# Optimization experiments

Measured on AMD Instinct MI355X. Metric: run time of the kernel, lower is better.

The kernel has to match this reference:

```python
"""Hybrid bidirectional encoder layer (Hymba-style parallel head groups): a short gated centred convolution group and a bidirectional RWKV-7 time-mixing group share one combined input projection and one output projection. Each layer uses DeepNorm post-normalisation.

Inputs:  x_prompt (BATCH, SEQ, D_MODEL), x_sample (DEC_BATCH, DEC_SEQ, D_MODEL), then the shared weights.
Outputs: (y_prompt (BATCH, SEQ, D_MODEL), y_sample (DEC_BATCH, DEC_SEQ, D_MODEL)).
"""
import jax, jax.numpy as jnp
from jax import lax

D_MODEL = 1024
BATCH = 8
SEQ = 2048
DEPTH = 1
DEC_BATCH = 2
DEC_SEQ = 16384

EXPAND = 2
D_MIX = EXPAND * D_MODEL
D_CONV = D_MIX // 2
D_RWKV = D_MIX - D_CONV
HEAD_DIM = 64
N_HEADS = D_RWKV // HEAD_DIM
CONV_WIDTH = 3
R_DECAY = 64
R_ICLR = 64
N_DIRS = 2
N_CONV_IN = 4 * D_CONV
N_RWKV_IN = 4 * D_RWKV + N_DIRS * R_DECAY + N_DIRS * R_ICLR
N_IN = N_CONV_IN + N_RWKV_IN
LN_EPS = 1e-5
LNX_EPS = 64e-5
DN_ALPHA = (2.0 * DEPTH) ** 0.25
DN_BETA = (8.0 * DEPTH) ** -0.25


def layer_norm(x, g, b, eps=LN_EPS):
    xf = x.astype(jnp.float32)
    mu = jnp.mean(xf, -1, keepdims=True)
    var = jnp.mean(jnp.square(xf - mu), -1, keepdims=True)
    return ((xf - mu) * lax.rsqrt(var + eps) * g.astype(jnp.float32) + b.astype(jnp.float32)).astype(x.dtype)


def shift_prev(u):
    return jnp.pad(u, ((0, 0), (1, 0), (0, 0)))[:, :-1]


def shift_next(u):
    return jnp.pad(u, ((0, 0), (0, 1), (0, 0)))[:, 1:]


def short_conv_branch(u, conv_w, conv_b):
    h, bg, cg, z = jnp.split(u, 4, axis=-1)
    p = cg * h
    q = conv_w[0] * shift_prev(p) + conv_w[1] * p + conv_w[2] * shift_next(p) + conv_b
    return bg * q * jax.nn.silu(z)


def rwkv7_scan(r, w, k, v, kk, a):
    xs = tuple(jnp.moveaxis(t, 2, 0) for t in (r, w, k, v, kk, a))
    d, b, _, h, n = r.shape

    def step(S, inp):
        r_t, w_t, k_t, v_t, kk_t, a_t = inp
        sa = jnp.einsum('dbhvk,dbhk->dbhv', S, kk_t)
        S = (S * w_t[..., None, :]
             - sa[..., :, None] * (kk_t * a_t)[..., None, :]
             + v_t[..., :, None] * k_t[..., None, :])
        return S, jnp.einsum('dbhvk,dbhk->dbhv', S, r_t)

    S0 = jnp.zeros((d, b, h, n, n), jnp.float32)
    _, ys = lax.scan(step, S0, xs)
    return jnp.moveaxis(ys, 0, 2)


def rwkv7_branch(u, mu, w0, w_up, a0, a_up, k_k, k_a, r_k, lnx_g, lnx_b):
    out_dtype = u.dtype
    u = u.astype(jnp.float32)
    B, T, _ = u.shape
    c = 0.5 * (shift_prev(u) + shift_next(u))
    m = u + mu.astype(jnp.float32) * (c - u)
    r, k, v, z, lw, la = jnp.split(
        m, [D_RWKV, 2 * D_RWKV, 3 * D_RWKV, 4 * D_RWKV, 4 * D_RWKV + N_DIRS * R_DECAY], axis=-1)
    lw = lw.reshape(B, T, N_DIRS, R_DECAY)
    la = la.reshape(B, T, N_DIRS, R_ICLR)
    wlog = -jax.nn.softplus(-(w0.astype(jnp.float32)
                              + jnp.einsum('btdr,drc->btdc', jnp.tanh(lw), w_up.astype(jnp.float32)))) - 0.5
    decay = jnp.exp(-jnp.exp(wlog))
    a = jax.nn.sigmoid(a0.astype(jnp.float32) + jnp.einsum('btdr,drc->btdc', la, a_up.astype(jnp.float32)))
    kk = (k * k_k.astype(jnp.float32)).reshape(B, T, N_HEADS, HEAD_DIM)
    kk = kk / jnp.maximum(jnp.sqrt(jnp.sum(kk * kk, -1, keepdims=True)), 1e-12)
    kd = k[:, :, None, :] * (1.0 + (a - 1.0) * k_a.astype(jnp.float32))

    def dir_stack(t):
        t = jnp.moveaxis(t, 2, 0).reshape(N_DIRS, B, T, N_HEADS, HEAD_DIM)
        return jnp.stack([t[0], t[1, :, ::-1]])

    def shared(t):
        return jnp.broadcast_to(t.reshape(B, T, 1, -1), (B, T, N_DIRS, t.shape[-1] if t.ndim == 3 else -1))

    kk_flat = kk.reshape(B, T, D_RWKV)
    ys = rwkv7_scan(dir_stack(shared(r)), dir_stack(decay), dir_stack(kd),
                    dir_stack(shared(v)), dir_stack(shared(kk_flat)), dir_stack(a))
    y = ys[0] + ys[1, :, ::-1]
    mean = jnp.mean(y, -1, keepdims=True)
    var = jnp.mean(jnp.square(y - mean), -1, keepdims=True)
    yn = (y - mean) * lax.rsqrt(var + LNX_EPS)
    yn = yn * lnx_g.astype(jnp.float32).reshape(N_HEADS, HEAD_DIM) + lnx_b.astype(jnp.float32).reshape(N_HEADS, HEAD_DIM)
    rh = r.reshape(B, T, N_HEADS, HEAD_DIM)
    kbar = (0.5 * (kd[:, :, 0] + kd[:, :, 1])).reshape(B, T, N_HEADS, HEAD_DIM)
    vh = v.reshape(B, T, N_HEADS, HEAD_DIM)
    bonus = jnp.sum(rh * kbar * r_k.astype(jnp.float32), -1, keepdims=True) * vh
    out = (yn + bonus).reshape(B, T, D_RWKV) * jax.nn.silu(z)
    return out.astype(out_dtype)


def encoder_layer(x, w_in, conv_w, conv_b, shift_mu, w0, w_up, a0, a_up, k_k, k_a, r_k,
                  lnx_g, lnx_b, w_out, ln_g, ln_b):
    u = jnp.einsum('btd,dn->btn', x, w_in)
    y_conv = short_conv_branch(u[..., :N_CONV_IN], conv_w, conv_b)
    y_rwkv = rwkv7_branch(u[..., N_CONV_IN:], shift_mu, w0, w_up, a0, a_up, k_k, k_a, r_k, lnx_g, lnx_b)
    y = jnp.einsum('btm,md->btd', jnp.concatenate([y_conv, y_rwkv], -1), w_out)
    return layer_norm(DN_ALPHA * x + y, ln_g, ln_b)


def trunk(x, emb_ln_g, emb_ln_b, w_in, conv_w, conv_b, shift_mu, w0, w_up, a0, a_up, k_k, k_a, r_k,
          lnx_g, lnx_b, w_out, ln_g, ln_b):
    x = layer_norm(x, emb_ln_g, emb_ln_b)
    for l in range(DEPTH):
        x = encoder_layer(x, w_in[l], conv_w[l], conv_b[l], shift_mu[l], w0[l], w_up[l], a0[l], a_up[l],
                          k_k[l], k_a[l], r_k[l], lnx_g[l], lnx_b[l], w_out[l], ln_g[l], ln_b[l])
    return x


def setup_inputs(seed: int = 0) -> dict:
    key = jax.random.key(seed)
    ks = jax.random.split(key, 20)
    nrm = jax.random.normal
    L = DEPTH
    f32 = jnp.float32
    return {
        "x_prompt": nrm(ks[0], (BATCH, SEQ, D_MODEL), f32),
        "x_sample": nrm(ks[1], (DEC_BATCH, DEC_SEQ, D_MODEL), f32),
        "emb_ln_g": 1.0 + 0.02 * nrm(ks[2], (D_MODEL,), f32),
        "emb_ln_b": 0.02 * nrm(ks[3], (D_MODEL,), f32),
        "w_in": nrm(ks[4], (L, D_MODEL, N_IN), f32) * D_MODEL ** -0.5,
        "conv_w": nrm(ks[5], (L, CONV_WIDTH, D_CONV), f32) * CONV_WIDTH ** -0.5,
        "conv_b": 0.02 * nrm(ks[6], (L, D_CONV), f32),
        "shift_mu": jax.random.uniform(ks[7], (L, N_RWKV_IN), f32, 0.0, 1.0),
        "w0": jax.random.uniform(ks[8], (L, N_DIRS, D_RWKV), f32, -6.5, -1.5),
        "w_up": nrm(ks[9], (L, N_DIRS, R_DECAY, D_RWKV), f32) * 0.1 * R_DECAY ** -0.5,
        "a0": 0.1 * nrm(ks[10], (L, N_DIRS, D_RWKV), f32),
        "a_up": nrm(ks[11], (L, N_DIRS, R_ICLR, D_RWKV), f32) * R_ICLR ** -0.5,
        "k_k": 0.85 + 0.02 * nrm(ks[12], (L, D_RWKV), f32),
        "k_a": 1.0 + 0.02 * nrm(ks[13], (L, D_RWKV), f32),
        "r_k": 0.1 * nrm(ks[14], (L, N_HEADS, HEAD_DIM), f32),
        "lnx_g": 1.0 + 0.02 * nrm(ks[15], (L, D_RWKV), f32),
        "lnx_b": 0.02 * nrm(ks[16], (L, D_RWKV), f32),
        "w_out": nrm(ks[17], (L, D_MIX, D_MODEL), f32) * (D_MIX ** -0.5) * DN_BETA,
        "ln_g": 1.0 + 0.02 * nrm(ks[18], (L, D_MODEL), f32),
        "ln_b": 0.02 * nrm(ks[19], (L, D_MODEL), f32),
    }


def reference(x_prompt, x_sample, emb_ln_g, emb_ln_b, w_in, conv_w, conv_b, shift_mu, w0, w_up, a0, a_up,
              k_k, k_a, r_k, lnx_g, lnx_b, w_out, ln_g, ln_b):
    y_prompt = trunk(x_prompt, emb_ln_g, emb_ln_b, w_in, conv_w, conv_b, shift_mu, w0, w_up, a0, a_up,
                     k_k, k_a, r_k, lnx_g, lnx_b, w_out, ln_g, ln_b)
    y_sample = trunk(x_sample, emb_ln_g, emb_ln_b, w_in, conv_w, conv_b, shift_mu, w0, w_up, a0, a_up,
                     k_k, k_a, r_k, lnx_g, lnx_b, w_out, ln_g, ln_b)
    return (y_prompt, y_sample)
```

## Files before the change

### kernel.hip

```cpp
#include <hip/hip_runtime.h>
#include <hip/hip_cooperative_groups.h>
#include <cstdio>
#include <cstdint>
namespace cg = cooperative_groups;
namespace pg8 {
#define PG8_LAS __attribute__((address_space(3)))
typedef unsigned short bf16_t;
typedef short bf16x8 __attribute__((ext_vector_type(8)));
typedef float f32x4 __attribute__((ext_vector_type(4)));
typedef unsigned u32x4 __attribute__((ext_vector_type(4)));
constexpr int BM = 256, BK = 64, HALF = 128, HTB = HALF * BK * 2  , STAGE_BYTES = 8 * HTB, NXCD = 8, WGM = 4;

__host__ __device__ __forceinline__ int lds_byte(int r, int c) { const int st = (r >> 4) * 2 + (c >> 5), rr = r & 15, cc = c & 31, ob = rr * 64 + cc * 2; return st * 1024 + (ob ^ (((ob >> 9) & 1) << 5)); }
__host__ __device__ __forceinline__ void stage_rc(int b, int& R, int& C) { const int st = b / 1024, sb = b % 1024, swz = sb ^ (((sb >> 9) & 1) << 5); R = (st >> 1) * 16 + swz / 64; C = (st & 1) * 32 + (swz % 64) / 2; }
__host__ __device__ __forceinline__ int perm32(int rho) { const int n = rho >> 4, i = rho & 15; return 8 * (i >> 2) + 4 * n + (i & 3); }

struct Unit { int pm, pn; };
struct Gemm { const bf16_t* A; const bf16_t* Bt; int M, N, K; };

struct StaticOrder {
    int nM, nN, nwg, G, c;
    __host__ __device__ void init(int M, int N, int G_, int c_) { nM = M / BM; nN = N / BM; nwg = nM * nN; G = G_; c = c_; }
    __host__ __device__ bool next(int i, Unit& u) const {
        const long L = (long)i * G + c; if (L >= nwg) return false;
// ... 60 lines not shown
    for (;;) {
        const bool has_next = S.next(ui + 1, nxt);
        const char* nA = has_next ? (const char*)g.A + (size_t)nxt.pm * tstep : cA; const char* nB = has_next ? (const char*)g.Bt + (size_t)nxt.pn * tstep : cB;
        for (int t = 0; t < nt; t += 2) {
            const bool last = (t == nt - 2);
            const char* a1 = cA + (size_t)(t + 1) * kstep;
            const char* a2 = last ? nA : cA + (size_t)(t + 2) * kstep; const char* b2 = last ? nB : cB + (size_t)(t + 2) * kstep;
            const char* a3 = a2 + kstep; const char* b3 = b2 + kstep;
            if (last && has_next) S.a_ready(nxt);
            if constexpr (SP2) {
            PG8_LDB(B0, 0, 0); PG8_LDB(B1, 0, 1); PG8_SCHED; PG8_LDA(At, 0, 0); PG8_STAGE(PG8_SA(1, 1), a1 + hstep, voffA);
            PG8_WAIT_V(8); PG8_WAIT_L(0); PG8_BAR; PG8_MMA(0, 0, At, B0); PG8_MMA(0, 1, At, B1); PG8_BAR; PG8_SCHED;
            PG8_LDA(At, 0, 1); PG8_STAGE(PG8_SB(0, 0), b2, voffB); PG8_STAGE(PG8_SB(0, 1), b2 + hstep, voffB); PG8_STAGE(PG8_SA(0, 0), a2, voffA);
            PG8_WAIT_V(8); PG8_WAIT_L(0); PG8_BAR; PG8_MMA(1, 0, At, B0); PG8_MMA(1, 1, At, B1); PG8_BAR; PG8_SCHED;
            PG8_LDB(B0, 1, 0); PG8_LDB(B1, 1, 1); PG8_SCHED; PG8_LDA(At, 1, 0); PG8_STAGE(PG8_SA(0, 1), a2 + hstep, voffA);
            PG8_WAIT_V(8); PG8_WAIT_L(0); PG8_BAR; PG8_MMA(0, 0, At, B0); PG8_MMA(0, 1, At, B1); PG8_BAR; PG8_SCHED;
            PG8_LDA(At, 1, 1); PG8_STAGE(PG8_SB(1, 0), b3, voffB); PG8_STAGE(PG8_SB(1, 1), b3 + hstep, voffB); PG8_STAGE(PG8_SA(1, 0), a3, voffA);
            PG8_WAIT_V(8); PG8_WAIT_L(0); PG8_BAR; PG8_MMA(1, 0, At, B0); PG8_MMA(1, 1, At, B1); PG8_BAR; PG8_SCHED;
            } else {
            PG8_LDB(B0, 0, 0); PG8_SCHED; PG8_LDA(At, 0, 0); PG8_STAGE(PG8_SA(1, 1), a1 + hstep, voffA);
            PG8_WAIT_L(8); PG8_BAR; PG8_WAIT_L(0); PG8_MMA(0, 0, At, B0); PG8_BAR; PG8_SCHED;
            PG8_LDB(B1, 0, 1); PG8_STAGE(PG8_SB(0, 0), b2, voffB);
            PG8_BAR; PG8_WAIT_L(0); PG8_MMA(0, 1, At, B1); PG8_BAR;
            PG8_LDA(At, 0, 1); PG8_STAGE(PG8_SA(0, 0), a2, voffA);
            PG8_BAR; PG8_WAIT_L(0); PG8_MMA(1, 0, At, B0); PG8_BAR; PG8_SCHED;
            PG8_STAGE(PG8_SB(0, 1), b2 + hstep, voffB);
            PG8_WAIT_V(6); PG8_BAR; PG8_MMA(1, 1, At, B1); PG8_BAR;
            PG8_LDB(B0, 1, 0); PG8_SCHED; PG8_LDA(At, 1, 0); PG8_STAGE(PG8_SA(0, 1), a2 + hstep, voffA);
            PG8_WAIT_L(8); PG8_BAR; PG8_WAIT_L(0); PG8_MMA(0, 0, At, B0); PG8_BAR; PG8_SCHED;
            PG8_LDB(B1, 1, 1); PG8_STAGE(PG8_SB(1, 0), b3, voffB);
            PG8_BAR; PG8_WAIT_L(0); PG8_MMA(0, 1, At, B1); PG8_BAR;
            PG8_LDA(At, 1, 1); PG8_STAGE(PG8_SA(1, 0), a3, voffA);
            PG8_BAR; PG8_WAIT_L(0); PG8_MMA(1, 0, At, B0); PG8_BAR; PG8_SCHED;
            PG8_STAGE(PG8_SB(1, 1), b3 + hstep, voffB);
            PG8_WAIT_V(6); PG8_BAR; PG8_MMA(1, 1, At, B1); PG8_BAR;
            }
        }
        if constexpr (ALIGN_EPI) { if (wr == 0) PG8_BAR; }
        if constexpr (!Epi::AFTER_DRAIN) { E(acc, cur, wr, wc, fr, fq); S.done(cur); }
        if (!has_next) break;
#pragma unroll
        for (int a = 0; a < 2; ++a)
#pragma unroll
            for (int b = 0; b < 2; ++b)
#pragma unroll
                for (int m = 0; m < 4; ++m)
#pragma unroll
                    for (int n = 0; n < 2; ++n) acc[a][b][m][n] = (f32x4){0.f, 0.f, 0.f, 0.f};
        cur = nxt; cA = nA; cB = nB; ++ui;
        if constexpr (ALIGN_EPI) { if (wr == 1) PG8_BAR; }
    }
    PG8_WAIT_V(0);
    if constexpr (!ALIGN_EPI) { if (wr == 0) PG8_BAR; }
    PG8_BAR;
    if constexpr (Epi::AFTER_DRAIN) { E.fused(acc, cur, wr, wc, fr, fq, lds, wid, lane); S.done(cur); }
#undef PG8_SA
#undef PG8_SB
#undef PG8_STAGE
#undef PG8_LDA
#undef PG8_LDB
#undef PG8_MMA
#undef PG8_WAIT_V
#undef PG8_WAIT_L
#undef PG8_BAR
#undef PG8_SCHED
}
}

typedef unsigned short bf16_t;
typedef float f32x4 __attribute__((ext_vector_type(4)));
typedef unsigned u32x4 __attribute__((ext_vector_type(4)));
typedef unsigned u32x2 __attribute__((ext_vector_type(2)));

constexpr int D = 1024, NIN = 8448, DR = 1024, UW = 6400  , URW = 2048  ;
constexpr int SLAB = 16384, NTOK = 49152;
constexpr float DN_ALPHA = 1.189207115002721f;
constexpr size_t WS_WIN = 0;
constexpr size_t WS_WOUT = WS_WIN + (size_t)NIN * D * 2;
constexpr size_t WS_STATS = WS_WOUT + (size_t)D * 2048 * 2;
constexpr size_t WS_XN = WS_STATS + (size_t)NTOK * 2 * 4;
constexpr size_t WS_U = WS_XN + (size_t)SLAB * D * 2;
constexpr size_t WS_YS = WS_U + (size_t)SLAB * UW * 2;
constexpr size_t WS_BON = WS_YS + (size_t)2 * SLAB * DR * 4;
constexpr size_t WS_YMIX = WS_BON + (size_t)2 * SLAB * 16 * 4;
constexpr size_t WS_TMP = WS_YS;
constexpr size_t WS_PQ = WS_YMIX;
constexpr size_t WS_SST = WS_YMIX + (size_t)SLAB * 2048 * 2;
constexpr size_t WS_BAR = WS_SST + (size_t)2048 * 4096 * 4;
constexpr size_t WS_END = WS_BAR + 16384;
static_assert(WS_END <= (size_t)512 * 1024 * 1024, "ws map");
constexpr int LDS_BYTES = 147456;

struct Params { const float* in[20]; float* out; unsigned char* ws; };
typedef const Params __attribute__((address_space(4)))* KP;
#define KP_FRESH(p) asm volatile("" : "+s"(p))
__device__ __forceinline__ int hw_tid(int wid0) { int l; asm volatile("v_mbcnt_lo_u32_b32 %0, -1, 0\n\tv_mbcnt_hi_u32_b32 %0, -1, %0" : "=v"(l)); return wid0 * 64 + l; }
enum { I_XP = 0, I_XS, I_EG, I_EB, I_WIN, I_CW, I_CB, I_MU, I_W0, I_WUP, I_A0, I_AUP, I_KK, I_KA, I_RK, I_LXG, I_LXB, I_WOUT, I_LG, I_LB };

__device__ __forceinline__ float bf2f(unsigned short h) { return __uint_as_float((unsigned)h << 16); }
__device__ __forceinline__ unsigned f2bf(float f) { unsigned u = __float_as_uint(f); return (u + 0x7fffu + ((u >> 16) & 1u)) >> 16; }
__device__ __forceinline__ unsigned pk2(float lo, float hi) { return f2bf(lo) | (f2bf(hi) << 16); }
typedef __bf16 bf16x2e_t __attribute__((ext_vector_type(2)));
typedef float f32x2e __attribute__((ext_vector_type(2)));
__device__ __forceinline__ unsigned cvtpk_(float lo, float hi) { f32x2e v = {lo, hi}; bf16x2e_t b = __builtin_convertvector(v, bf16x2e_t); return __builtin_bit_cast(unsigned, b); }
__device__ __forceinline__ float shx(float v, int lane, int o) { return __int_as_float(__builtin_amdgcn_ds_bpermute((lane ^ o) << 2, __float_as_int(v))); }
__device__ __forceinline__ float wsum(float v, int lane) {
#pragma unroll
    for (int o = 32; o; o >>= 1) v += shx(v, lane, o);
    return v;
}
__device__ __forceinline__ float sigmoidf_(float x) { return 1.f / (1.f + __expf(-x)); }
__device__ __forceinline__ float siluf_(float x) { return x * sigmoidf_(x); }
__device__ __forceinline__ float rl(float v, int l) { return __int_as_float(__builtin_amdgcn_readlane(__float_as_int(v), l)); }

__device__ __forceinline__ void slab_info(int s, int& tok0, int& nseq, int& T) { if (s == 0) { tok0 = 0; nseq = 8; T = 2048; } else { tok0 = SLAB * s; nseq = 1; T = 16384; } }
__device__ __forceinline__ const float* slab_x(KP p, int s) { return s == 0 ? p->in[I_XP] : p->in[I_XS] + (size_t)(s - 1) * SLAB * D; }

__device__ __forceinline__ int orig_col(int jv) {
    if (jv >= 4096) return jv;
    const int pn = jv >> 8, bj = (jv >> 7) & 1, wc = (jv >> 5) & 3, fq = (jv >> 3) & 3, n = (jv >> 2) & 1, j = jv & 3;
    return (2 * bj + n) * 1024 + 64 * pn + 16 * wc + 4 * fq + j;
}

__device__ void phase_weights(KP p, int wid0) {
    KP_FRESH(p);
    int gt = blockIdx.x * 512 + hw_tid(wid0); asm volatile("" : "+v"(gt)); const int nt = gridDim.x * 512;
    bf16_t* win = (bf16_t*)(p->ws + WS_WIN); bf16_t* wout = (bf16_t*)(p->ws + WS_WOUT);
    const float* w_in = p->in[I_WIN]; const float* w_out = p->in[I_WOUT];
    for (int idx = gt; idx < NIN * 128; idx += nt) {
        const int jv = idx % NIN, kg = idx / NIN, oc = orig_col(jv);
        float v[8];
#pragma unroll
        for (int i = 0; i < 8; ++i) v[i] = w_in[(size_t)(kg * 8 + i) * NIN + oc];
        u32x4 w; w.x = pk2(v[0], v[1]); w.y = pk2(v[2], v[3]); w.z = pk2(v[4], v[5]); w.w = pk2(v[6], v[7]);
        *(u32x4*)(win + (size_t)jv * D + kg * 8) = w;
    }
    for (int idx = gt; idx < D * 256; idx += nt) {
        const int n = idx % D, kg = idx / D;
        float v[8];
#pragma unroll
        for (int i = 0; i < 8; ++i) v[i] = w_out[(size_t)(kg * 8 + i) * D + n];
        u32x4 w; w.x = pk2(v[0], v[1]); w.y = pk2(v[2], v[3]); w.z = pk2(v[4], v[5]); w.w = pk2(v[6], v[7]);
        *(u32x4*)(wout + (size_t)n * 2048 + kg * 8) = w;
    }
}

__device__ __forceinline__ bf16_t* xn_buf(KP p, int s) { return s == 1 ? (bf16_t*)(p->out + (size_t)2 * SLAB * D) : (bf16_t*)(p->ws + WS_XN); }
__device__ __forceinline__ void phase_ln(KP p, int s, int wid0, int wg0) {
    KP_FRESH(p);
    int tid_ = hw_tid(wid0); asm volatile("" : "+v"(tid_)); int lane = tid_ & 63; const int gw = ((int)blockIdx.x - wg0) * 8 + (tid_ >> 6), nw = ((int)gridDim.x - wg0) * 8;
    const float* x = slab_x(p, s); bf16_t* xn = xn_buf(p, s); float* stats = (float*)(p->ws + WS_STATS) + (size_t)s * SLAB * 2;
    const float4* g4 = (const float4*)p->in[I_EG]; const float4* b4 = (const float4*)p->in[I_EB];
    for (int gi = gw; gi < SLAB / 4; gi += nw) {
        const int r0 = gi * 4;
        asm volatile("" : "+v"(lane));
        float4 v[4][4];
#pragma unroll
        for (int k = 0; k < 4; ++k)
#pragma unroll
            for (int i = 0; i < 4; ++i) v[k][i] = ((const float4*)(x + (size_t)(r0 + k) * D))[lane + 64 * i];
#pragma unroll
        for (int k = 0; k < 4; ++k) {
            const int r = r0 + k;
            float sum = 0.f;
#pragma unroll
            for (int i = 0; i < 4; ++i) sum += v[k][i].x + v[k][i].y + v[k][i].z + v[k][i].w;
            const float mean = wsum(sum, lane) * (1.f / 1024.f);
            float sq = 0.f;
#pragma unroll
            for (int i = 0; i < 4; ++i) { float a = v[k][i].x - mean, b = v[k][i].y - mean, c = v[k][i].z - mean, d = v[k][i].w - mean; sq += a * a + b * b + c * c + d * d; }
            const float rstd = rsqrtf(wsum(sq, lane) * (1.f / 1024.f) + 1e-5f);
            if (lane == 0) { stats[r * 2] = mean; stats[r * 2 + 1] = rstd; }
#pragma unroll
            for (int i = 0; i < 4; ++i) {
                const float4 g = g4[lane + 64 * i], b = b4[lane + 64 * i];
                u32x2 w; w.x = cvtpk_((v[k][i].x - mean) * rstd * g.x + b.x, (v[k][i].y - mean) * rstd * g.y + b.y);
                w.y = cvtpk_((v[k][i].z - mean) * rstd * g.z + b.z, (v[k][i].w - mean) * rstd * g.w + b.w);
                *(u32x2*)(xn + (size_t)r * D + (lane + 64 * i) * 4) = w;
            }
        }
    }
}

struct EpiU {
    static constexpr bool PERM = true, AFTER_DRAIN = false;
    bf16_t* U; bf16_t* TMP; const float* mu;
    __device__ __forceinline__ void operator()(const f32x4 (&acc)[2][2][4][2], const pg8::Unit& u, int wr, int wc, int fr, int fq) const {
        const int row0 = u.pm * 256 + wr * 64 + fr;
        if (u.pn < 16) {
            const int ch0 = 64 * u.pn + 16 * wc + 4 * fq;
#pragma unroll
            for (int ai = 0; ai < 2; ++ai)
#pragma unroll
                for (int m = 0; m < 4; ++m) {
                    bf16_t* rowp = U + (size_t)(row0 + ai * 128 + m * 16) * UW + ch0;
                    const f32x4 h = acc[ai][0][m][0], B = acc[ai][0][m][1], C = acc[ai][1][m][0], z = acc[ai][1][m][1];
                    float pp[4], gg[4];
#pragma unroll
                    for (int j = 0; j < 4; ++j) { pp[j] = C[j] * h[j]; gg[j] = B[j] * siluf_(z[j]); }
                    u32x2 w0; w0.x = pk2(pp[0], pp[1]); w0.y = pk2(pp[2], pp[3]);
                    u32x2 w1; w1.x = pk2(gg[0], gg[1]); w1.y = pk2(gg[2], gg[3]);
                    *(u32x2*)rowp = w0; *(u32x2*)(rowp + 1024) = w1;
                }
        } else {
            const int col0 = 256 * (u.pn - 16) + 32 * wc + 8 * fq; const bool zt = (u.pn >= 28) && (u.pn < 32);
            if (zt) {
#pragma unroll
                for (int ai = 0; ai < 2; ++ai)
#pragma unroll
                    for (int m = 0; m < 4; ++m) {
                        bf16_t* rowp = U + (size_t)(row0 + ai * 128 + m * 16) * UW + URW + col0;
#pragma unroll
                        for (int bj = 0; bj < 2; ++bj) {
                            const f32x4 v0 = acc[ai][bj][m][0], v1 = acc[ai][bj][m][1];
                            u32x4 w; w.x = pk2(v0[0], v0[1]); w.y = pk2(v0[2], v0[3]); w.z = pk2(v1[0], v1[1]); w.w = pk2(v1[2], v1[3]);
                            *(u32x4*)(rowp + bj * 128) = w;
                        }
                    }
            } else {
#define EPI_DPP(old_, src_, ctrl_) __int_as_float(__builtin_amdgcn_update_dpp(__float_as_int(old_), __float_as_int(src_), ctrl_, 0xf, 0xf, false))
#pragma unroll
                for (int ai = 0; ai < 2; ++ai)
#pragma unroll
                    for (int bj = 0; bj < 2; ++bj) {
                        const int cb = col0 + bj * 128;
                        const f32x4 mu0 = *(const f32x4*)(mu + cb), mu1 = *(const f32x4*)(mu + cb + 4);
                        const bool th = (u.pn == 32) && (bj == 0);
                        const int blk = 4 * u.pm + 2 * ai + wr;
#pragma unroll
                        for (int m = 0; m < 4; ++m) {
                            u32x4 wv;
#pragma unroll
                            for (int n = 0; n < 2; ++n) {
                                const f32x4 cur = acc[ai][bj][m][n], mun = n ? mu1 : mu0;
                                f32x4 o;
#pragma unroll
                                for (int j = 0; j < 4; ++j) {
                                    const float po = (m > 0) ? EPI_DPP(0.f, acc[ai][bj][m > 0 ? m - 1 : 0][n][j], 0x121) : 0.f;
                                    const float no = (m < 3) ? EPI_DPP(0.f, acc[ai][bj][m < 3 ? m + 1 : 3][n][j], 0x12F) : 0.f;
                                    const float pv = EPI_DPP(po, cur[j], 0x111), nx = EPI_DPP(no, cur[j], 0x101);
                                    float v = cur[j] + mun[j] * (0.5f * (pv + nx) - cur[j]);
                                    if (th) v = 1.f - 2.f * __builtin_amdgcn_rcpf(1.f + __builtin_amdgcn_exp2f(2.88539008f * v));
                                    o[j] = v;
                                }
                                if (n == 0) { wv.x = pk2(o[0], o[1]); wv.y = pk2(o[2], o[3]); } else { wv.z = pk2(o[0], o[1]); wv.w = pk2(o[2], o[3]); }
                            }
                            *(u32x4*)(U + (size_t)(row0 + ai * 128 + m * 16) * UW + URW + cb) = wv;
                            if ((m == 0 && fr < 2) || (m == 3 && fr >= 14)) {
                                const int w4 = (m == 0) ? fr : fr - 12;
                                const f32x4 v0 = acc[ai][bj][m][0], v1 = acc[ai][bj][m][1];
                                u32x4 w; w.x = pk2(v0[0], v0[1]); w.y = pk2(v0[2], v0[3]); w.z = pk2(v1[0], v1[1]); w.w = pk2(v1[2], v1[3]);
                                *(u32x4*)(TMP + ((size_t)blk * 4 + w4) * 4352 + cb) = w;
                            }
                        }
                    }
#undef EPI_DPP
            }
        }
    }
};

struct EpiOut {
    static constexpr bool PERM = true, AFTER_DRAIN = false;
    float* out; const float* x; const float* stats; const float* eg; const float* eb;
    __device__ __forceinline__ void operator()(const f32x4 (&acc)[2][2][4][2], const pg8::Unit& u, int wr, int wc, int fr, int fq) const {
        const int row0 = u.pm * 256 + wr * 64 + fr, col0 = u.pn * 256 + wc * 32 + 8 * fq;
#pragma unroll
        for (int ai = 0; ai < 2; ++ai)
#pragma unroll
            for (int m = 0; m < 4; ++m) {
                const int row = row0 + ai * 128 + m * 16;
                const float mean = stats[row * 2], rstd = stats[row * 2 + 1];
#pragma unroll
                for (int bj = 0; bj < 2; ++bj)
#pragma unroll
                    for (int n = 0; n < 2; ++n) {
                        const int c = col0 + bj * 128 + 4 * n;
                        const float4 xv = *(const float4*)(x + (size_t)row * D + c), g = *(const float4*)(eg + c), b = *(const float4*)(eb + c);
                        const f32x4 a = acc[ai][bj][m][n];
                        float4 o;
                        o.x = DN_ALPHA * ((xv.x - mean) * rstd * g.x + b.x) + a[0]; o.y = DN_ALPHA * ((xv.y - mean) * rstd * g.y + b.y) + a[1];
                        o.z = DN_ALPHA * ((xv.z - mean) * rstd * g.z + b.z) + a[2]; o.w = DN_ALPHA * ((xv.w - mean) * rstd * g.w + b.w) + a[3];
                        *(float4*)(out + (size_t)row * D + c) = o;
                    }
            }
    }
// ... 338 lines not shown
            bf16x8 bh[2], bl[2];
            split_frag(S[0], S[1], bh[0], bl[0]); split_frag(S[2], S[3], bh[1], bl[1]);
#pragma unroll
            for (int mt = 0; mt < 4; ++mt) {
                f32x4 acc = qv[mt];
#pragma unroll
                for (int ks = 0; ks < 2; ++ks) { acc = MFMA16(ah[mt][ks], bh[ks], acc); acc = MFMA16(ah[mt][ks], bl[ks], acc); }
                S[mt] = acc;
            }
        }
    }
}

__device__ void phase_combine(KP p, int s, int wid0) {
    KP_FRESH(p);
    int tid_ = hw_tid(wid0); asm volatile("" : "+v"(tid_));
    const int lane = tid_ & 63, wid = tid_ >> 6, fr = lane & 15, q = lane >> 4;
    int tok0, nseq, T; slab_info(s, tok0, nseq, T);
    const int lgseg = (s == 0) ? 3 : 6, nseg = 1 << lgseg, nwork = nseq * 32 * 4;
    const float* PQ = (const float*)(p->ws + WS_PQ); float* SST = (float*)(p->ws + WS_SST);
    for (int wk = blockIdx.x * 8 + wid; wk < nwork; wk += gridDim.x * 8) {
        const int nt = wk & 3, chain = wk >> 2;
        f32x4 S[4];
#pragma unroll
        for (int mt = 0; mt < 4; ++mt) S[mt] = (f32x4){0.f, 0.f, 0.f, 0.f};
        struct CStep { bf16x8 ah[4][2]; f32x4 q[4]; };
#define CMB_LOAD(c, gg) do { const int g_ = (gg) < nseg - 1 ? (gg) : nseg - 2; const unsigned char* b_ = (const unsigned char*)(PQ + ((size_t)chain * nseg + g_) * 8192); \
        _Pragma("unroll") for (int mt = 0; mt < 4; ++mt) { (c).q[mt] = *(const f32x4*)(b_ + 16384 + ((mt * 4 + nt) * 64 + lane) * 16); \
            _Pragma("unroll") for (int ks = 0; ks < 2; ++ks) (c).ah[mt][ks] = *(const bf16x8*)(b_ + (((mt * 2 + ks) * 2 + 0) * 64 + lane) * 16); } } while (0)
        CStep c0, c1, c2;
        CMB_LOAD(c0, 0); CMB_LOAD(c1, 1); CMB_LOAD(c2, 2);
        for (int g = 0; g < nseg; ++g) {
            const size_t item = (size_t)chain * nseg + g;
#pragma unroll
            for (int mt = 0; mt < 4; ++mt) *(f32x4*)(SST + item * 4096 + ((mt * 4 + nt) * 64 + lane) * 4) = S[mt];
            if (g == nseg - 1) break;
            const CStep cc = c0; c0 = c1; c1 = c2;
            CMB_LOAD(c2, g + 3);
            bf16x8 bh[2], bl[2];
            split_frag(S[0], S[1], bh[0], bl[0]); split_frag(S[2], S[3], bh[1], bl[1]);
#pragma unroll
            for (int mt = 0; mt < 4; ++mt) {
                f32x4 acc = cc.q[mt];
#pragma unroll
                for (int ks = 0; ks < 2; ++ks) { acc = MFMA16(cc.ah[mt][ks], bh[ks], acc); acc = MFMA16(cc.ah[mt][ks], bl[ks], acc); }
                S[mt] = acc;
            }
        }
#undef CMB_LOAD
    }
}

DI void unpack8(u32x4 w, float (&f)[8]) { f[0] = lo16(w.x); f[1] = hi16(w.x); f[2] = lo16(w.y); f[3] = hi16(w.y); f[4] = lo16(w.z); f[5] = hi16(w.z); f[6] = lo16(w.w); f[7] = hi16(w.w); }
__device__ void phase_shift(KP p, int s, int wid0) {
    KP_FRESH(p);
    int tid_ = hw_tid(wid0); asm volatile("" : "+v"(tid_));
    int tok0, nseq, T; slab_info(s, tok0, nseq, T);
    const bf16_t* SB = (const bf16_t*)(p->ws + WS_TMP); bf16_t* U = (bf16_t*)(p->ws + WS_U);
    const float* mu = p->in[I_MU];
    const int gt = blockIdx.x * 512 + tid_, nt = gridDim.x * 512;
    for (int unit = gt; unit < 416 * 512; unit += nt) {
        const int cg0 = unit % 416, cg = cg0 < 384 ? cg0 : cg0 + 128, be = unit / 416, blk = be >> 1, e = be & 1, c0 = cg * 8;
        const int r = blk * 64 + (e ? 63 : 0), t = r & (T - 1);
        const bool tanh_cols = (c0 >= 4096) && (c0 < 4096 + 128);
        const bf16_t* sb = SB + (size_t)blk * 4 * 4352 + c0;
        float prev[8], cur[8], nxt[8], m[8];
        { const f32x4 a = *(const f32x4*)(mu + c0), b = *(const f32x4*)(mu + c0 + 4); m[0] = a[0]; m[1] = a[1]; m[2] = a[2]; m[3] = a[3]; m[4] = b[0]; m[5] = b[1]; m[6] = b[2]; m[7] = b[3]; }
        if (e == 0) {
            if (t > 0) unpack8(*(const u32x4*)(sb - 4352), prev); else { for (int k = 0; k < 8; ++k) prev[k] = 0.f; }
            unpack8(*(const u32x4*)sb, cur); unpack8(*(const u32x4*)(sb + 4352), nxt);
        } else {
            unpack8(*(const u32x4*)(sb + 2 * 4352), prev); unpack8(*(const u32x4*)(sb + 3 * 4352), cur);
            if (t < T - 1) unpack8(*(const u32x4*)(sb + 4 * 4352), nxt); else { for (int k = 0; k < 8; ++k) nxt[k] = 0.f; }
        }
        float o[8];
#pragma unroll
        for (int k = 0; k < 8; ++k) {
            float v = cur[k] + m[k] * (0.5f * (prev[k] + nxt[k]) - cur[k]);
            if (tanh_cols) v = 1.f - 2.f * __builtin_amdgcn_rcpf(1.f + __expf(2.f * v));
            o[k] = v;
        }
        *(u32x4*)(U + (size_t)r * UW + URW + c0) = (u32x4){cvtpk(o[0], o[1]), cvtpk(o[2], o[3]), cvtpk(o[4], o[5]), cvtpk(o[6], o[7])};
    }
}

__device__ void phase_post(KP p, int s, int wid0) {
    KP_FRESH(p);
    int tid_ = hw_tid(wid0); asm volatile("" : "+v"(tid_));
    const int lane = tid_ & 63, gw = blockIdx.x * 8 + (tid_ >> 6), nw = gridDim.x * 8;
    int tok0, nseq, T; slab_info(s, tok0, nseq, T);
    const bf16_t* U = (const bf16_t*)(p->ws + WS_U);
    const bf16_t* YS = (const bf16_t*)(p->ws + WS_YS); const float* BON = (const float*)(p->ws + WS_BON);
    bf16_t* ymix = (bf16_t*)(p->ws + WS_YMIX);
    for (int unit = gw; unit < (SLAB / 16) * 2; unit += nw) {
        const int half = unit & 1, r0 = (unit >> 1) * 16, c0 = half * 512 + lane * 8, h = c0 >> 6;
        float cw0[8], cw1[8], cw2[8], cbv[8], lg[8], lb[8];
        {
            const float* cw = p->in[I_CW]; const float* cb = p->in[I_CB]; const float* g = p->in[I_LXG]; const float* b = p->in[I_LXB];
#pragma unroll
            for (int e = 0; e < 8; ++e) { cw0[e] = cw[c0 + e]; cw1[e] = cw[1024 + c0 + e]; cw2[e] = cw[2048 + c0 + e]; cbv[e] = cb[c0 + e]; lg[e] = g[c0 + e]; lb[e] = b[c0 + e]; }
        }
        const int t0 = r0 & (T - 1);
        const bf16_t* up = U + (size_t)r0 * UW + c0;
        float pprev[8], pcur[8], pnxt[8], zprev[8], zcur[8], znxt[8], muz[8];
        if (t0 > 0) { unpack8(*(const u32x4*)(up - UW), pprev); unpack8(*(const u32x4*)(up - UW + URW + 3072), zprev); } else { for (int e = 0; e < 8; ++e) { pprev[e] = 0.f; zprev[e] = 0.f; } }
        unpack8(*(const u32x4*)up, pcur); unpack8(*(const u32x4*)(up + URW + 3072), zcur);
        { const float* mu = p->in[I_MU];
#pragma unroll
          for (int e = 0; e < 8; ++e) muz[e] = mu[3072 + c0 + e]; }
        for (int ib = 0; ib < 16; ib += 4) {
            u32x4 rp[4], rg[4], rv[4], rz[4], ry0[4], ry1[4]; float bonv[4];
#pragma unroll
            for (int r = 0; r < 4; ++r) {
                const int i = ib + r, row = r0 + i;
                const bf16_t* ur = up + (size_t)i * UW;
                rp[r] = (t0 + i < T - 1) ? *(const u32x4*)(ur + UW) : (u32x4){0u, 0u, 0u, 0u};
                rz[r] = (t0 + i < T - 1) ? *(const u32x4*)(ur + UW + URW + 3072) : (u32x4){0u, 0u, 0u, 0u};
                rg[r] = *(const u32x4*)(ur + 1024); rv[r] = *(const u32x4*)(ur + URW + 2048);
                ry0[r] = *(const u32x4*)(YS + (size_t)row * DR + c0); ry1[r] = *(const u32x4*)(YS + ((size_t)SLAB + row) * DR + c0);
                bonv[r] = BON[(size_t)row * 16 + h] + BON[((size_t)SLAB + row) * 16 + h];
            }
#pragma unroll
            for (int r = 0; r < 4; ++r) {
                const int row = r0 + ib + r;
                float gg[8], vv[8], zz[8], y[8], y1[8];
                unpack8(rp[r], pnxt); unpack8(rg[r], gg); unpack8(rv[r], vv); unpack8(rz[r], znxt); unpack8(ry0[r], y); unpack8(ry1[r], y1);
#pragma unroll
                for (int e = 0; e < 8; ++e) { zz[e] = zcur[e] + muz[e] * (0.5f * (zprev[e] + znxt[e]) - zcur[e]); zprev[e] = zcur[e]; zcur[e] = znxt[e]; }
                const float bon = bonv[r];
#pragma unroll
                for (int e = 0; e < 8; ++e) y[e] += y1[e];
                float sum = 0.f;
#pragma unroll
                for (int e = 0; e < 8; ++e) sum += y[e];
                sum += shx(sum, lane, 1); sum += shx(sum, lane, 2); sum += shx(sum, lane, 4);
                const float mean = sum * (1.f / 64.f);
                float sq = 0.f;
#pragma unroll
                for (int e = 0; e < 8; ++e) { const float dl = y[e] - mean; sq += dl * dl; }
                sq += shx(sq, lane, 1); sq += shx(sq, lane, 2); sq += shx(sq, lane, 4);
                const float rstd = rsqrtf(sq * (1.f / 64.f) + 64e-5f);
                float oc[8], orw[8];
#pragma unroll
                for (int e = 0; e < 8; ++e) {
                    oc[e] = gg[e] * (cw0[e] * pprev[e] + cw1[e] * pcur[e] + cw2[e] * pnxt[e] + cbv[e]);
                    orw[e] = ((y[e] - mean) * rstd * lg[e] + lb[e] + bon * vv[e]) * (zz[e] * fsig(zz[e]));
                    pprev[e] = pcur[e]; pcur[e] = pnxt[e];
                }
                *(u32x4*)(ymix + (size_t)row * 2048 + c0) = (u32x4){cvtpk(oc[0], oc[1]), cvtpk(oc[2], oc[3]), cvtpk(oc[4], oc[5]), cvtpk(oc[6], oc[7])};
                *(u32x4*)(ymix + (size_t)row * 2048 + 1024 + c0) = (u32x4){cvtpk(orw[0], orw[1]), cvtpk(orw[2], orw[3]), cvtpk(orw[4], orw[5]), cvtpk(orw[6], orw[7])};
            }
        }
    }
}

__device__ void phase_lnout(KP p, int s, int wid0) {
    KP_FRESH(p);
    int tid_ = hw_tid(wid0); asm volatile("" : "+v"(tid_)); int lane = tid_ & 63; const int gw = blockIdx.x * 8 + (tid_ >> 6), nw = gridDim.x * 8;
    float* out = p->out + (size_t)s * SLAB * D;
    const float4* g4 = (const float4*)p->in[I_LG]; const float4* b4 = (const float4*)p->in[I_LB];
    for (int r0 = gw; r0 < SLAB; r0 += 4 * nw) {
        asm volatile("" : "+v"(lane));
        float4 v[4][4];
#pragma unroll
        for (int k = 0; k < 4; ++k)
#pragma unroll
            for (int i = 0; i < 4; ++i) v[k][i] = ((const float4*)(out + (size_t)(r0 + k * nw) * D))[lane + 64 * i];
#pragma unroll
        for (int k = 0; k < 4; ++k) {
            float4* xp = (float4*)(out + (size_t)(r0 + k * nw) * D);
            float sum = 0.f;
#pragma unroll
            for (int i = 0; i < 4; ++i) sum += v[k][i].x + v[k][i].y + v[k][i].z + v[k][i].w;
            const float mean = wsum(sum, lane) * (1.f / 1024.f);
            float sq = 0.f;
#pragma unroll
            for (int i = 0; i < 4; ++i) { float a = v[k][i].x - mean, b = v[k][i].y - mean, c = v[k][i].z - mean, d = v[k][i].w - mean; sq += a * a + b * b + c * c + d * d; }
            const float rstd = rsqrtf(wsum(sq, lane) * (1.f / 1024.f) + 1e-5f);
#pragma unroll
            for (int i = 0; i < 4; ++i) {
                const float4 g = g4[lane + 64 * i], b = b4[lane + 64 * i];
                float4 o; o.x = (v[k][i].x - mean) * rstd * g.x + b.x; o.y = (v[k][i].y - mean) * rstd * g.y + b.y; o.z = (v[k][i].z - mean) * rstd * g.z + b.z; o.w = (v[k][i].w - mean) * rstd * g.w + b.w;
                xp[lane + 64 * i] = o;
            }
        }
    }
}

#define LAS __attribute__((address_space(3)))
#define XB_TMO      128
#define XB_XCNT(j)  (256  + 64 * (j))
#define XB_XSUB(j)  (1280 + 64 * (j))
#define XB_XGEN(j)  (2304 + 64 * (j))
#define XB_TOP      3328
#define XB_TOPGEN   3392
#define XCD_BAR_WORDS 3456
#define XB_SPIN_CAP (1u << 18)

__device__ __forceinline__ unsigned xb_ld(unsigned* p)              { return __hip_atomic_load(p, __ATOMIC_RELAXED, __HIP_MEMORY_SCOPE_AGENT); }
__device__ __forceinline__ unsigned xb_add(unsigned* p, unsigned v) { return __hip_atomic_fetch_add(p, v, __ATOMIC_RELAXED, __HIP_MEMORY_SCOPE_AGENT); }
__device__ __forceinline__ unsigned xb_xcc_id() { return (unsigned)__builtin_amdgcn_s_getreg((3 << 11) | 20) & 0xFu; }
#define XB_SPIN(cond, bar) do { unsigned _sp = 0; while (cond) { __builtin_amdgcn_s_sleep(1); \
    if ((++_sp & 255u) == 0u) { if (xb_ld(&(bar)[XB_TMO])) break; if (_sp > XB_SPIN_CAP) { atomicAdd(&(bar)[XB_TMO], 1u); break; } } } } while (0)

struct XcdBarrier {
    unsigned* bar; unsigned x;
    volatile LAS unsigned* st;
};

__device__ __forceinline__ XcdBarrier xcd_barrier_post(unsigned* bar, volatile LAS unsigned* st) {
    XcdBarrier b; b.bar = bar; b.x = xb_xcc_id(); b.st = st;
    if (threadIdx.x == 0) (void)xb_add(&bar[XB_XCNT(b.x)], 1u);
    return b;
}
__device__ __forceinline__ void xcd_barrier_complete(unsigned* bar, unsigned x, unsigned& nloc, unsigned& nx) {
    const unsigned G = gridDim.x * gridDim.y * gridDim.z;
    unsigned sum, cnt, mine, sp = 0u;
    for (;;) {
        sum = 0u; cnt = 0u; mine = 0u;
#pragma unroll
        for (unsigned j = 0; j < 16; ++j) { const unsigned c = xb_ld(&bar[XB_XCNT(j)]); sum += c; cnt += (c > 0u) ? 1u : 0u; mine = (j == x) ? c : mine; }
        if (sum == G) break;
        __builtin_amdgcn_s_sleep(1);
        if ((++sp & 255u) == 0u) { if (xb_ld(&bar[XB_TMO])) break; if (sp > XB_SPIN_CAP) { atomicAdd(&bar[XB_TMO], 1u); break; } }
    }
    nloc = mine > 0u ? mine : 1u; nx = cnt > 0u ? cnt : 1u;
}

__device__ __forceinline__ void xcd_barrier(const XcdBarrier& b) {
    asm volatile("s_waitcnt vmcnt(0)" ::: "memory");
    __syncthreads();
    if (threadIdx.x == 0) {
        unsigned* bar = b.bar;
        __builtin_amdgcn_s_waitcnt(0);
        unsigned nloc = b.st[0], nx = b.st[1];
        if (nloc == 0u) { xcd_barrier_complete(bar, b.x, nloc, nx); b.st[0] = nloc; b.st[1] = nx; }
        const unsigned old = xb_add(&bar[XB_XSUB(b.x)], 1u);
        const unsigned gen = old / nloc;
        if (old + 1u == (gen + 1u) * nloc) {
            __builtin_amdgcn_fence(__ATOMIC_RELEASE, "agent");
            asm volatile("s_waitcnt vmcnt(0)" ::: "memory");
            const unsigned og = xb_add(&bar[XB_TOP], 1u);
            const unsigned tg = og / nx;
            if (og + 1u == (tg + 1u) * nx) xb_add(&bar[XB_TOPGEN], 1u);
            else XB_SPIN(xb_ld(&bar[XB_TOPGEN]) == tg, bar);
            __builtin_amdgcn_fence(__ATOMIC_ACQUIRE, "agent");
            xb_add(&bar[XB_XGEN(b.x)], 1u);
            asm volatile("s_waitcnt vmcnt(0)" ::: "memory");
        } else {
            XB_SPIN(xb_ld(&bar[XB_XGEN(b.x)]) == gen, bar);
            __builtin_amdgcn_fence(__ATOMIC_ACQUIRE, "agent");
            asm volatile("s_waitcnt vmcnt(0)" ::: "memory");
        }
    }
    __syncthreads();
}

#ifndef REP_SHIFT
#define REP_SHIFT 1
#endif
#ifndef REP_G2
#define REP_G2 1
#endif
#ifndef REP_SCAN
#define REP_SCAN 1
#endif
#ifndef REP_POST
#define REP_POST 1
#endif
#ifndef REP_G1
#define REP_G1 1
#endif
#define GBAR() xcd_barrier(bar)
__global__ void __launch_bounds__(512, 2) fwd_megakernel(Params p_unused) {
    extern __shared__ __attribute__((aligned(16))) unsigned char lds_raw[];
    PG8_LAS unsigned char* lds = (PG8_LAS unsigned char*)lds_raw;
    cg::grid_group grid = cg::this_grid();
    KP p = (KP)__builtin_amdgcn_kernarg_segment_ptr();
    if (threadIdx.x < 2) ((volatile LAS unsigned*)(lds + LDS_BYTES - 64))[threadIdx.x] = 0u;
    __syncthreads();
    {
        unsigned* bw = (unsigned*)(((const Params __attribute__((address_space(4)))*)__builtin_amdgcn_kernarg_segment_ptr())->ws + WS_BAR);
        if (blockIdx.x == 0) { for (int w = threadIdx.x; w < XCD_BAR_WORDS; w += 512) __hip_atomic_store(bw + w, 0u, __ATOMIC_RELAXED, __HIP_MEMORY_SCOPE_AGENT); __threadfence(); }
        grid.sync();
    }
    XcdBarrier bar = xcd_barrier_post((unsigned*)(((const Params __attribute__((address_space(4)))*)__builtin_amdgcn_kernarg_segment_ptr())->ws + WS_BAR), (volatile LAS unsigned*)(lds + LDS_BYTES - 64));
    const int wid0 = __builtin_amdgcn_readfirstlane((int)threadIdx.x >> 6);
    phase_weights(p, wid0);
    for (int s = -1; s < 3; ++s) {
        if (s == 0) GBAR();
        if (s >= 0)
        for (int rep = 0; rep < REP_G1; ++rep) {
            if (rep) GBAR();
            KP_FRESH(p);
            pg8::Gemm g; g.A = xn_buf(p, s); g.Bt = (const bf16_t*)(p->ws + WS_WIN); g.M = SLAB; g.N = NIN; g.K = D;
            pg8::StaticOrder S; S.init(g.M, g.N, gridDim.x, blockIdx.x);
            EpiU E; E.U = (bf16_t*)(p->ws + WS_U); E.TMP = (bf16_t*)(p->ws + WS_TMP); E.mu = p->in[I_MU];
            pg8::gemm_phase<EpiU, pg8::StaticOrder, true, true>(lds, g, S, E, wid0);
        }
        {
            const int wg0 = (s >= 0 && gridDim.x > 64) ? 64 : 0;
            if (s < 2 && (int)blockIdx.x >= wg0) phase_ln(p, s + 1, wid0, wg0);
        }
        if (s < 0) continue;
        GBAR();
        for (int rep = 0; rep < REP_SHIFT; ++rep) {
        phase_shift(p, s, wid0);
        GBAR();
        }
        for (int rep = 0; rep < REP_SCAN; ++rep) {
        phase_scan<1>(p, s, lds_raw, wid0);
        GBAR();
        if (s > 0 && gridDim.x >= 128) phase_combine_ring(p, s, wid0, lds_raw); else phase_combine(p, s, wid0);
        GBAR();
        phase_scan<2>(p, s, lds_raw, wid0);
        GBAR();
        }
        for (int rep = 0; rep < REP_POST; ++rep) {
        phase_post(p, s, wid0);
        GBAR();
        }
        for (int rep = 0; rep < REP_G2; ++rep) {
            if (rep) GBAR();
            KP_FRESH(p);
            pg8::Gemm g; g.A = (const bf16_t*)(p->ws + WS_YMIX); g.Bt = (const bf16_t*)(p->ws + WS_WOUT); g.M = SLAB; g.N = D; g.K = 2048;
            pg8::StaticOrder S; S.init(g.M, g.N, gridDim.x, blockIdx.x);
            EpiOut E; E.out = p->out + (size_t)s * SLAB * D; E.x = slab_x(p, s); E.stats = (const float*)(p->ws + WS_STATS) + (size_t)s * SLAB * 2; E.eg = p->in[I_EG]; E.eb = p->in[I_EB];
            pg8::gemm_phase<EpiOut, pg8::StaticOrder, true, true>(lds, g, S, E, wid0);
        }
        GBAR();
        phase_lnout(p, s, wid0);
    }
}

extern "C" void kernel_launch(void* const* d_in, const int* in_sizes, int n_in, void* d_out, int out_size, void* d_ws, size_t ws_size, hipStream_t stream) {
    static int grid_blocks = 0;
    if (!grid_blocks) {
        int dev = 0, cus = 0, per_cu = 0;
        hipGetDevice(&dev);
        hipDeviceGetAttribute(&cus, hipDeviceAttributeMultiprocessorCount, dev);
        hipFuncSetAttribute((const void*)fwd_megakernel, hipFuncAttributeMaxDynamicSharedMemorySize, LDS_BYTES);
        hipOccupancyMaxActiveBlocksPerMultiprocessor(&per_cu, (const void*)fwd_megakernel, 512, LDS_BYTES);
        if (per_cu < 1) per_cu = 1;
        if (per_cu > 1) per_cu = 1;
        grid_blocks = cus * per_cu;
    }
    Params p{};
    for (int i = 0; i < 20; ++i) p.in[i] = (const float*)d_in[i];
    p.out = (float*)d_out; p.ws = (unsigned char*)d_ws;
    void* args[] = {&p};
    hipError_t e = hipLaunchCooperativeKernel((const void*)fwd_megakernel, dim3(grid_blocks), dim3(512), args, LDS_BYTES, stream);
    if (e != hipSuccess) fprintf(stderr, "cooperative launch failed: %s (grid %d)\n", hipGetErrorString(e), grid_blocks);
}
```

Before: 2.226 ms.

## Fuse short-conv branch output into input-GEMM epilogue with DPP neighbour exchange

Moves the gated centred convolution from the post phase into the input-projection GEMM epilogue. Neighbouring rows are exchanged with DPP row shifts, and only tile-boundary rows are patched up later in the shift phase from a small side buffer. This avoids writing p/g to U and reading them back in the post phase, cutting global traffic. In exchange the epilogue gets heavier, the workspace layout changes (YMIX is moved to overlap the YS region), and a fix-up pass that depends on cross-tile boundary handling is added.

```diff
diff --git a/kernel.hip b/kernel.hip
--- a/kernel.hip
+++ b/kernel.hip
@@ -166,10 +166,11 @@
 constexpr size_t WS_U = WS_XN + (size_t)SLAB * D * 2;
 constexpr size_t WS_YS = WS_U + (size_t)SLAB * UW * 2;
 constexpr size_t WS_BON = WS_YS + (size_t)2 * SLAB * DR * 4;
-constexpr size_t WS_YMIX = WS_BON + (size_t)2 * SLAB * 16 * 4;
+constexpr size_t WS_YMIX = WS_YS + (size_t)2 * SLAB * DR * 2;
+constexpr size_t WS_SB2 = WS_YS + (size_t)16 * 1024 * 1024;
 constexpr size_t WS_TMP = WS_YS;
-constexpr size_t WS_PQ = WS_YMIX;
-constexpr size_t WS_SST = WS_YMIX + (size_t)SLAB * 2048 * 2;
+constexpr size_t WS_PQ = WS_BON + (size_t)2 * SLAB * 16 * 4;
+constexpr size_t WS_SST = WS_PQ + (size_t)2048 * 8192 * 4;
 constexpr size_t WS_BAR = WS_SST + (size_t)2048 * 4096 * 4;
 constexpr size_t WS_END = WS_BAR + 16384;
 static_assert(WS_END <= (size_t)512 * 1024 * 1024, "ws map");
@@ -268,24 +269,47 @@
 
 struct EpiU {
     static constexpr bool PERM = true, AFTER_DRAIN = false;
-    bf16_t* U; bf16_t* TMP; const float* mu;
+    bf16_t* U; bf16_t* TMP; const float* mu; bf16_t* YM; bf16_t* SB2; const float* cw; const float* cb;
     __device__ __forceinline__ void operator()(const f32x4 (&acc)[2][2][4][2], const pg8::Unit& u, int wr, int wc, int fr, int fq) const {
         const int row0 = u.pm * 256 + wr * 64 + fr;
         if (u.pn < 16) {
             const int ch0 = 64 * u.pn + 16 * wc + 4 * fq;
-#pragma unroll
-            for (int ai = 0; ai < 2; ++ai)
+            const f32x4 cw0 = *(const f32x4*)(cw + ch0), cw1 = *(const f32x4*)(cw + 1024 + ch0), cw2 = *(const f32x4*)(cw + 2048 + ch0), cbv = *(const f32x4*)(cb + ch0);
+#define EPI_DPP(old_, src_, ctrl_) __int_as_float(__builtin_amdgcn_update_dpp(__float_as_int(old_), __float_as_int(src_), ctrl_, 0xf, 0xf, false))
+#pragma unroll
+            for (int ai = 0; ai < 2; ++ai) {
+                f32x4 pv_[4], gv_[4];
 #pragma unroll
                 for (int m = 0; m < 4; ++m) {
-                    bf16_t* rowp = U + (size_t)(row0 + ai * 128 + m * 16) * UW + ch0;
                     const f32x4 h = acc[ai][0][m][0], B = acc[ai][0][m][1], C = acc[ai][1][m][0], z = acc[ai][1][m][1];
-                    float pp[4], gg[4];
-#pragma unroll
-                    for (int j = 0; j < 4; ++j) { pp[j] = C[j] * h[j]; gg[j] = B[j] * siluf_(z[j]); }
-                    u32x2 w0; w0.x = pk2(pp[0], pp[1]); w0.y = pk2(pp[2], pp[3]);
-                    u32x2 w1; w1.x = pk2(gg[0], gg[1]); w1.y = pk2(gg[2], gg[3]);
-                    *(u32x2*)rowp = w0; *(u32x2*)(rowp + 1024) = w1;
-                }
+                    pv_[m] = C * h;
+#pragma unroll
+                    for (int j = 0; j < 4; ++j) gv_[m][j] = B[j] * siluf_(z[j]);
+                }
+                const int blk = 4 * u.pm + 2 * ai + wr;
+#pragma unroll
+                for (int m = 0; m < 4; ++m) {
+                    float y[4];
+#pragma unroll
+                    for (int j = 0; j < 4; ++j) {
+                        const float po = (m > 0) ? EPI_DPP(0.f, pv_[m > 0 ? m - 1 : 0][j], 0x121) : 0.f, no = (m < 3) ? EPI_DPP(0.f, pv_[m < 3 ? m + 1 : 3][j], 0x12F) : 0.f;
+                        const float pr = EPI_DPP(po, pv_[m][j], 0x111), nx = EPI_DPP(no, pv_[m][j], 0x101);
+                        y[j] = gv_[m][j] * (cw0[j] * pr + cw1[j] * pv_[m][j] + cw2[j] * nx + cbv[j]);
+                    }
+                    u32x2 wy; wy.x = pk2(y[0], y[1]); wy.y = pk2(y[2], y[3]);
+                    *(u32x2*)(YM + (size_t)(row0 + ai * 128 + m * 16) * 2048 + ch0) = wy;
+                    if ((m == 0 && fr < 2) || (m == 3 && fr >= 14)) {
+                        const int w4 = (m == 0) ? fr : fr - 12;
+                        u32x2 wp; wp.x = pk2(pv_[m][0], pv_[m][1]); wp.y = pk2(pv_[m][2], pv_[m][3]);
+                        *(u32x2*)(SB2 + ((size_t)blk * 6 + w4) * 1024 + ch0) = wp;
+                        if (w4 == 0 || w4 == 3) {
+                            u32x2 wg; wg.x = pk2(gv_[m][0], gv_[m][1]); wg.y = pk2(gv_[m][2], gv_[m][3]);
+                            *(u32x2*)(SB2 + ((size_t)blk * 6 + (w4 == 0 ? 4 : 5)) * 1024 + ch0) = wg;
+                        }
+                    }
+                }
+            }
+#undef EPI_DPP
         } else {
             const int col0 = 256 * (u.pn - 16) + 32 * wc + 8 * fq; const bool zt = (u.pn >= 28) && (u.pn < 32);
             if (zt) {
@@ -790,6 +814,25 @@
         }
         *(u32x4*)(U + (size_t)r * UW + URW + c0) = (u32x4){cvtpk(o[0], o[1]), cvtpk(o[2], o[3]), cvtpk(o[4], o[5]), cvtpk(o[6], o[7])};
     }
+    const bf16_t* SB2 = (const bf16_t*)(p->ws + WS_SB2); bf16_t* ymix = (bf16_t*)(p->ws + WS_YMIX);
+    const float* cw = p->in[I_CW]; const float* cb = p->in[I_CB];
+    for (int unit = gt; unit < 128 * 512; unit += nt) {
+        const int cg = unit & 127, be = unit >> 7, blk = be >> 1, e = be & 1, c0 = cg * 8;
+        const int r = blk * 64 + (e ? 63 : 0), t = r & (T - 1);
+        const bf16_t* sb = SB2 + (size_t)blk * 6 * 1024 + c0;
+        float prev[8], cur[8], nxt[8], gg[8];
+        if (e == 0) {
+            if (t > 0) unpack8(*(const u32x4*)(sb - 3 * 1024), prev); else { for (int k = 0; k < 8; ++k) prev[k] = 0.f; }
+            unpack8(*(const u32x4*)sb, cur); unpack8(*(const u32x4*)(sb + 1024), nxt); unpack8(*(const u32x4*)(sb + 4 * 1024), gg);
+        } else {
+            unpack8(*(const u32x4*)(sb + 2 * 1024), prev); unpack8(*(const u32x4*)(sb + 3 * 1024), cur); unpack8(*(const u32x4*)(sb + 5 * 1024), gg);
+            if (t < T - 1) unpack8(*(const u32x4*)(sb + 6 * 1024), nxt); else { for (int k = 0; k < 8; ++k) nxt[k] = 0.f; }
+        }
+        float o[8];
+#pragma unroll
+        for (int k = 0; k < 8; ++k) o[k] = gg[k] * (cw[c0 + k] * prev[k] + cw[1024 + c0 + k] * cur[k] + cw[2048 + c0 + k] * nxt[k] + cb[c0 + k]);
+        *(u32x4*)(ymix + (size_t)r * 2048 + c0) = (u32x4){cvtpk(o[0], o[1]), cvtpk(o[2], o[3]), cvtpk(o[4], o[5]), cvtpk(o[6], o[7])};
+    }
 }
 
 __device__ void phase_post(KP p, int s, int wid0) {
@@ -802,37 +845,33 @@
     bf16_t* ymix = (bf16_t*)(p->ws + WS_YMIX);
     for (int unit = gw; unit < (SLAB / 16) * 2; unit += nw) {
         const int half = unit & 1, r0 = (unit >> 1) * 16, c0 = half * 512 + lane * 8, h = c0 >> 6;
-        float cw0[8], cw1[8], cw2[8], cbv[8], lg[8], lb[8];
+        float lg[8], lb[8], muz[8];
         {
-            const float* cw = p->in[I_CW]; const float* cb = p->in[I_CB]; const float* g = p->in[I_LXG]; const float* b = p->in[I_LXB];
-#pragma unroll
-            for (int e = 0; e < 8; ++e) { cw0[e] = cw[c0 + e]; cw1[e] = cw[1024 + c0 + e]; cw2[e] = cw[2048 + c0 + e]; cbv[e] = cb[c0 + e]; lg[e] = g[c0 + e]; lb[e] = b[c0 + e]; }
+            const float* g = p->in[I_LXG]; const float* b = p->in[I_LXB]; const float* mu = p->in[I_MU];
+#pragma unroll
+            for (int e = 0; e < 8; ++e) { lg[e] = g[c0 + e]; lb[e] = b[c0 + e]; muz[e] = mu[3072 + c0 + e]; }
         }
         const int t0 = r0 & (T - 1);
-        const bf16_t* up = U + (size_t)r0 * UW + c0;
-        float pprev[8], pcur[8], pnxt[8], zprev[8], zcur[8], znxt[8], muz[8];
-        if (t0 > 0) { unpack8(*(const u32x4*)(up - UW), pprev); unpack8(*(const u32x4*)(up - UW + URW + 3072), zprev); } else { for (int e = 0; e < 8; ++e) { pprev[e] = 0.f; zprev[e] = 0.f; } }
-        unpack8(*(const u32x4*)up, pcur); unpack8(*(const u32x4*)(up + URW + 3072), zcur);
-        { const float* mu = p->in[I_MU];
-#pragma unroll
-          for (int e = 0; e < 8; ++e) muz[e] = mu[3072 + c0 + e]; }
+        const bf16_t* up = U + (size_t)r0 * UW + URW + c0;
+        float zprev[8], zcur[8], znxt[8];
+        if (t0 > 0) unpack8(*(const u32x4*)(up - UW + 3072), zprev); else { for (int e = 0; e < 8; ++e) zprev[e] = 0.f; }
+        unpack8(*(const u32x4*)(up + 3072), zcur);
         for (int ib = 0; ib < 16; ib += 4) {
-            u32x4 rp[4], rg[4], rv[4], rz[4], ry0[4], ry1[4]; float bonv[4];
+            u32x4 rv[4], rz[4], ry0[4], ry1[4]; float bonv[4];
 #pragma unroll
             for (int r = 0; r < 4; ++r) {
                 const int i = ib + r, row = r0 + i;
                 const bf16_t* ur = up + (size_t)i * UW;
-                rp[r] = (t0 + i < T - 1) ? *(const u32x4*)(ur + UW) : (u32x4){0u, 0u, 0u, 0u};
-                rz[r] = (t0 + i < T - 1) ? *(const u32x4*)(ur + UW + URW + 3072) : (u32x4){0u, 0u, 0u, 0u};
-                rg[r] = *(const u32x4*)(ur + 1024); rv[r] = *(const u32x4*)(ur + URW + 2048);
+                rz[r] = (t0 + i < T - 1) ? *(const u32x4*)(ur + UW + 3072) : (u32x4){0u, 0u, 0u, 0u};
+                rv[r] = *(const u32x4*)(ur + 2048);
                 ry0[r] = *(const u32x4*)(YS + (size_t)row * DR + c0); ry1[r] = *(const u32x4*)(YS + ((size_t)SLAB + row) * DR + c0);
                 bonv[r] = BON[(size_t)row * 16 + h] + BON[((size_t)SLAB + row) * 16 + h];
             }
 #pragma unroll
             for (int r = 0; r < 4; ++r) {
                 const int row = r0 + ib + r;
-                float gg[8], vv[8], zz[8], y[8], y1[8];
-                unpack8(rp[r], pnxt); unpack8(rg[r], gg); unpack8(rv[r], vv); unpack8(rz[r], znxt); unpack8(ry0[r], y); unpack8(ry1[r], y1);
+                float vv[8], zz[8], y[8], y1[8];
+                unpack8(rv[r], vv); unpack8(rz[r], znxt); unpack8(ry0[r], y); unpack8(ry1[r], y1);
 #pragma unroll
                 for (int e = 0; e < 8; ++e) { zz[e] = zcur[e] + muz[e] * (0.5f * (zprev[e] + znxt[e]) - zcur[e]); zprev[e] = zcur[e]; zcur[e] = znxt[e]; }
                 const float bon = bonv[r];
@@ -848,14 +887,9 @@
                 for (int e = 0; e < 8; ++e) { const float dl = y[e] - mean; sq += dl * dl; }
                 sq += shx(sq, lane, 1); sq += shx(sq, lane, 2); sq += shx(sq, lane, 4);
                 const float rstd = rsqrtf(sq * (1.f / 64.f) + 64e-5f);
-                float oc[8], orw[8];
-#pragma unroll
-                for (int e = 0; e < 8; ++e) {
-                    oc[e] = gg[e] * (cw0[e] * pprev[e] + cw1[e] * pcur[e] + cw2[e] * pnxt[e] + cbv[e]);
-                    orw[e] = ((y[e] - mean) * rstd * lg[e] + lb[e] + bon * vv[e]) * (zz[e] * fsig(zz[e]));
-                    pprev[e] = pcur[e]; pcur[e] = pnxt[e];
-                }
-                *(u32x4*)(ymix + (size_t)row * 2048 + c0) = (u32x4){cvtpk(oc[0], oc[1]), cvtpk(oc[2], oc[3]), cvtpk(oc[4], oc[5]), cvtpk(oc[6], oc[7])};
+                float orw[8];
+#pragma unroll
+                for (int e = 0; e < 8; ++e) orw[e] = ((y[e] - mean) * rstd * lg[e] + lb[e] + bon * vv[e]) * (zz[e] * fsig(zz[e]));
                 *(u32x4*)(ymix + (size_t)row * 2048 + 1024 + c0) = (u32x4){cvtpk(orw[0], orw[1]), cvtpk(orw[2], orw[3]), cvtpk(orw[4], orw[5]), cvtpk(orw[6], orw[7])};
             }
         }
@@ -1003,7 +1037,7 @@
             KP_FRESH(p);
             pg8::Gemm g; g.A = xn_buf(p, s); g.Bt = (const bf16_t*)(p->ws + WS_WIN); g.M = SLAB; g.N = NIN; g.K = D;
             pg8::StaticOrder S; S.init(g.M, g.N, gridDim.x, blockIdx.x);
-            EpiU E; E.U = (bf16_t*)(p->ws + WS_U); E.TMP = (bf16_t*)(p->ws + WS_TMP); E.mu = p->in[I_MU];
+            EpiU E; E.U = (bf16_t*)(p->ws + WS_U); E.TMP = (bf16_t*)(p->ws + WS_TMP); E.mu = p->in[I_MU]; E.YM = (bf16_t*)(p->ws + WS_YMIX); E.SB2 = (bf16_t*)(p->ws + WS_SB2); E.cw = p->in[I_CW]; E.cb = p->in[I_CB];
             pg8::gemm_phase<EpiU, pg8::StaticOrder, true, true>(lds, g, S, E, wid0);
         }
         {
```

After: 2.154 ms. 3.2% less time.
